# Performance work log

Hardware: AMD Instinct MI355X
Metric: run time of the kernel (lower is better)

Reference implementation:

```python
"""Hybrid autoregressive decoder trunk with DEPTH interleaved layers.

Even layers use a short gated convolution mixer. Odd layers use a mixture of dilated sliding-window attentions. Every token-mixing sub-layer also carries 4 memory cross-attention heads. All head groups of a layer share one combined input projection and one output projection. Each layer is followed by a ConvFFN channel mixer. Every sub-layer is sandwich RMS-normalised, and the post-norm output is added to the residual.

Inputs:
  x          (BATCH, SEQ, D_MODEL) float32   residual stream
  mem        (BATCH, 256, D_MODEL) float32   fixed memory tokens
  positions  (BATCH, SEQ) int32              token positions for rotary
  plus learned parameters (see setup_inputs).
Output: (BATCH, SEQ, D_MODEL).
"""
import jax, jax.numpy as jnp
from jax import lax

D_MODEL = 4096
BATCH = 1
SEQ = 8192
DEPTH = 2

N_MIXERS = 2
HEAD_DIM = 128
N_GROUP_HEADS = D_MODEL // 256
GROUP_WIDTH = N_GROUP_HEADS * HEAD_DIM
DILATED_GROUPS = ((128, 1), (512, 4), (2048, 16))
BLOCK = 128
CONV_WIDTH = 3 * D_MODEL // 4
SHORT_CONV = 3
MEM_TOKENS = 256
MEM_HEADS = 4
MEM_HEAD_DIM = D_MODEL // 16
MEM_WIDTH = MEM_HEADS * MEM_HEAD_DIM
D_FF = 11008
ROPE_THETA = 10000.0
EPS = 1e-6
NEG_INF = -1e30


def rmsnorm(x, g):
    xf = x.astype(jnp.float32)
    y = xf * lax.rsqrt(jnp.mean(xf * xf, axis=-1, keepdims=True) + EPS)
    return (y * g.astype(jnp.float32)).astype(x.dtype)


def causal_dwconv3(u, w):
    up = jnp.pad(u, ((0, 0), (SHORT_CONV - 1, 0), (0, 0)))
    return w[0] * up[:, :-2] + w[1] * up[:, 1:-1] + w[2] * up[:, 2:]


def rope_tables(positions):
    half = HEAD_DIM // 2
    inv_freq = ROPE_THETA ** (-jnp.arange(half, dtype=jnp.float32) * 2.0 / HEAD_DIM)
    ang = positions.astype(jnp.float32)[..., None] * inv_freq
    return jnp.cos(ang)[:, :, None, None, :], jnp.sin(ang)[:, :, None, None, :]


def apply_rope(t, cos, sin):
    tf = t.astype(jnp.float32)
    t1, t2 = jnp.split(tf, 2, axis=-1)
    return jnp.concatenate([t1 * cos - t2 * sin, t2 * cos + t1 * sin], axis=-1).astype(t.dtype)


def memory_attend(q, mem_k, mem_v):
    B, S, _ = q.shape
    qh = q.reshape(B, S, MEM_HEADS, MEM_HEAD_DIM)
    s = jnp.einsum("bshe,bmhe->bhsm", qh, mem_k, preferred_element_type=jnp.float32) * (MEM_HEAD_DIM ** -0.5)
    p = jax.nn.softmax(s, axis=-1).astype(mem_v.dtype)
    o = jnp.einsum("bhsm,bmhe->bshe", p, mem_v)
    return o.reshape(B, S, MEM_WIDTH)


def dilated_window_attention(q, k, v, dilation, steps):
    """Causal dilated sliding window attention.

    Query t attends keys t, t-d, ..., t-steps*d. Keys are gathered by stride: the sequence is split into d residue classes t = m*d + r. Each class is a causal window of `steps` over m, swept in banded blocks (own block + previous block).

    q,k,v (B,S,H,Dh). Returns o (B,S,H,Dh) and log-sum-exp (B,S,H) in float32.
    """
    B, S, H, Dh = q.shape
    L = S // dilation
    nb = -(-L // BLOCK)
    Lp = nb * BLOCK

    def blocks(t):
        t = t.reshape(B, L, dilation, H, Dh)
        t = jnp.pad(t, ((0, 0), (0, Lp - L), (0, 0), (0, 0), (0, 0)))
        return t.reshape(B, nb, BLOCK, dilation, H, Dh)

    def with_prev(t):
        prev = jnp.pad(t, ((0, 0), (1, 0), (0, 0), (0, 0), (0, 0), (0, 0)))[:, :-1]
        return jnp.concatenate([prev, t], axis=2)

    qb = blocks(q)
    kw = with_prev(blocks(k))
    vw = with_prev(blocks(v))
    s = jnp.einsum("bnqrhe,bnkrhe->bnrhqk", qb, kw, preferred_element_type=jnp.float32) * (Dh ** -0.5)
    qi = jnp.arange(BLOCK)[:, None]
    ki = jnp.arange(2 * BLOCK)[None, :]
    back = BLOCK + qi - ki
    blk = jnp.arange(nb)[:, None, None]
    valid = (back >= 0) & (back <= steps) & ((blk > 0) | (ki >= BLOCK))
    s = jnp.where(valid[None, :, None, None], s, NEG_INF)
    m = jnp.max(s, axis=-1, keepdims=True)
    p = jnp.exp(s - m)
    den = jnp.sum(p, axis=-1, keepdims=True)
    o = jnp.einsum("bnrhqk,bnkrhe->bnqrhe", (p / den).astype(v.dtype), vw)
    lse = (m + jnp.log(den))[..., 0]
    o = o.reshape(B, Lp, dilation, H, Dh)[:, :L].reshape(B, S, H, Dh)
    lse = lse.transpose(0, 1, 4, 2, 3).reshape(B, Lp, dilation, H)[:, :L].reshape(B, S, H)
    return o, lse


def short_conv_mixer(xn, w_in, conv_w, w_out, mem_k, mem_v):
    h = xn @ w_in
    b_gate = h[..., :CONV_WIDTH]
    c_gate = h[..., CONV_WIDTH:2 * CONV_WIDTH]
    u = h[..., 2 * CONV_WIDTH:3 * CONV_WIDTH]
    q_mem = h[..., 3 * CONV_WIDTH:]
    y = b_gate * causal_dwconv3(c_gate * u, conv_w)
    y_mem = memory_attend(q_mem, mem_k, mem_v)
    return jnp.concatenate([y, y_mem], axis=-1) @ w_out


def dilated_attention_mixer(xn, w_in, w_out, cos, sin, mem_k, mem_v):
    B, S, _ = xn.shape
    n_self = len(DILATED_GROUPS) * 3 * GROUP_WIDTH
    h = xn @ w_in
    qkv = h[..., :n_self].reshape(B, S, len(DILATED_GROUPS), 3, N_GROUP_HEADS, HEAD_DIM)
    q = apply_rope(qkv[:, :, :, 0], cos, sin)
    k = apply_rope(qkv[:, :, :, 1], cos, sin)
    v = qkv[:, :, :, 2]
    outs, lses = [], []
    for g, (window, dilation) in enumerate(DILATED_GROUPS):
        o, lse = dilated_window_attention(q[:, :, g], k[:, :, g], v[:, :, g], dilation, window // dilation)
        outs.append(o)
        lses.append(lse)
    alpha = jax.nn.softmax(jnp.stack(lses, axis=0), axis=0)
    merged = jnp.sum(alpha[..., None] * jnp.stack(outs, axis=0).astype(jnp.float32), axis=0)
    merged = merged.astype(xn.dtype).reshape(B, S, GROUP_WIDTH)
    y_mem = memory_attend(h[..., n_self:], mem_k, mem_v)
    return jnp.concatenate([merged, y_mem], axis=-1) @ w_out


def conv_ffn(xn, w_gate, w_up, conv_w, w_down):
    g = causal_dwconv3(xn @ w_gate, conv_w)
    return (jax.nn.silu(g) * (xn @ w_up)) @ w_down


def setup_inputs(seed: int = 0) -> dict:
    key = jax.random.key(seed)
    ks = jax.random.split(key, 20)
    f32 = jnp.float32
    n_a = (DEPTH + 1) // 2
    n_b = DEPTH // 2

    def w(k, shape, fan_in):
        return jax.random.normal(k, shape, f32) * (fan_in ** -0.5)

    def gain(k, shape):
        return 1.0 + 0.02 * jax.random.normal(k, shape, f32)

    x = jax.random.normal(ks[0], (BATCH, SEQ, D_MODEL), f32)
    mem = jax.random.normal(ks[1], (BATCH, MEM_TOKENS, D_MODEL), f32)
    offset = jax.random.randint(ks[2], (BATCH, 1), 0, 4096, dtype=jnp.int32)
    positions = offset + jnp.arange(SEQ, dtype=jnp.int32)[None, :]
    n_attn_in = len(DILATED_GROUPS) * 3 * GROUP_WIDTH + MEM_WIDTH
    return {
        "x": x,
        "mem": mem,
        "positions": positions,
        "g_mem": gain(ks[3], (D_MODEL,)),
        "w_mem_kv": w(ks[4], (D_MODEL, 2 * MEM_WIDTH), D_MODEL),
        "g_mix_pre": gain(ks[5], (DEPTH, D_MODEL)),
        "g_mix_post": gain(ks[6], (DEPTH, D_MODEL)),
        "g_ffn_pre": gain(ks[7], (DEPTH, D_MODEL)),
        "g_ffn_post": gain(ks[8], (DEPTH, D_MODEL)),
        "w_conv_in": w(ks[9], (n_a, D_MODEL, 3 * CONV_WIDTH + MEM_WIDTH), D_MODEL),
        "conv_mix_w": w(ks[10], (n_a, SHORT_CONV, CONV_WIDTH), SHORT_CONV),
        "w_conv_out": w(ks[11], (n_a, CONV_WIDTH + MEM_WIDTH, D_MODEL), CONV_WIDTH + MEM_WIDTH),
        "w_attn_in": w(ks[12], (n_b, D_MODEL, n_attn_in), D_MODEL),
        "w_attn_out": w(ks[13], (n_b, GROUP_WIDTH + MEM_WIDTH, D_MODEL), GROUP_WIDTH + MEM_WIDTH),
        "w_ffn_gate": w(ks[14], (DEPTH, D_MODEL, D_FF), D_MODEL),
        "w_ffn_up": w(ks[15], (DEPTH, D_MODEL, D_FF), D_MODEL),
        "conv_ffn_w": w(ks[16], (DEPTH, SHORT_CONV, D_FF), SHORT_CONV),
        "w_ffn_down": w(ks[17], (DEPTH, D_FF, D_MODEL), D_FF),
    }


def reference(x, mem, positions, g_mem, w_mem_kv, g_mix_pre, g_mix_post, g_ffn_pre, g_ffn_post,
              w_conv_in, conv_mix_w, w_conv_out, w_attn_in, w_attn_out,
              w_ffn_gate, w_ffn_up, conv_ffn_w, w_ffn_down):
    B = x.shape[0]
    kv = (rmsnorm(mem, g_mem) @ w_mem_kv).reshape(B, mem.shape[1], 2, MEM_HEADS, MEM_HEAD_DIM)
    mem_k, mem_v = kv[:, :, 0], kv[:, :, 1]
    cos, sin = rope_tables(positions)
    for i in range(DEPTH):
        j = i // N_MIXERS
        xn = rmsnorm(x, g_mix_pre[i])
        if i % N_MIXERS == 0:
            y = short_conv_mixer(xn, w_conv_in[j], conv_mix_w[j], w_conv_out[j], mem_k, mem_v)
        else:
            y = dilated_attention_mixer(xn, w_attn_in[j], w_attn_out[j], cos, sin, mem_k, mem_v)
        x = x + rmsnorm(y, g_mix_post[i])
        xn = rmsnorm(x, g_ffn_pre[i])
        y = conv_ffn(xn, w_ffn_gate[i], w_ffn_up[i], conv_ffn_w[i], w_ffn_down[i])
        x = x + rmsnorm(y, g_ffn_post[i])
    return x
```

## Files before the change

### kernel.hip

```cpp
#include <hip/hip_runtime.h>
#include <cstdio>
#include <cstdint>

#define LAS __attribute__((address_space(3)))
#define GAS __attribute__((address_space(1)))
typedef unsigned short bf16_t;
typedef short bf16x8 __attribute__((ext_vector_type(8)));
typedef short s16x4 __attribute__((ext_vector_type(4)));
typedef float f32x4 __attribute__((ext_vector_type(4)));
typedef unsigned u32x4 __attribute__((ext_vector_type(4)));
typedef unsigned u32x2 __attribute__((ext_vector_type(2)));

constexpr int SEQ = 8192, DM = 4096, DFF = 11008, CW = 3072, MW = 1024, GW = 2048, NMEM = 256, NHEAD = 16, HDIM = 128;
constexpr int N_CI = 3 * CW + MW;
constexpr int N_AI = 9 * GW + MW;
constexpr int N_GU = 2 * DFF;
constexpr int K_CO = CW + MW;
constexpr int K_AO = GW + MW;
constexpr float EPS = 1e-6f;

#ifndef ONE_LAUNCH
#define ONE_LAUNCH 1
#endif
constexpr int NPHASE = 19;
// ... 63 lines not shown
        int wgid = (int)L; { const int q = nwg / NXCD, r = nwg % NXCD, xcd = wgid % NXCD, off = wgid / NXCD; wgid = (xcd < r ? xcd * (q + 1) : r * (q + 1) + (xcd - r) * q) + off; }
        const int nig = WGM * nN, gid = wgid / nig, fm = gid * WGM, gsz = (nM - fm) < WGM ? (nM - fm) : WGM;
        u.pm = fm + ((wgid % nig) % gsz); u.pn = (wgid % nig) / gsz; return true;
    }
    __device__ __forceinline__ void a_ready(const Unit&) const {}
    __device__ __forceinline__ void done(const Unit&) const {}
};

struct EpiStore {
    static constexpr bool PERM = true, AFTER_DRAIN = false;
    bf16_t* O; int ldc;
    __device__ __forceinline__ void operator()(const f32x4 (&acc)[2][2][4][2], const Unit& u, int wr, int wc, int fr, int fq) const {
        const int row0 = u.pm * BM + wr * 64 + fr, col0 = u.pn * BM + wc * 32 + 8 * fq;
#pragma unroll
        for (int ai = 0; ai < 2; ++ai)
#pragma unroll
            for (int m = 0; m < 4; ++m) { bf16_t* rowp = O + (size_t)(row0 + ai * HALF + m * 16) * ldc + col0;
#pragma unroll
                for (int bj = 0; bj < 2; ++bj) { const f32x4 v0 = acc[ai][bj][m][0], v1 = acc[ai][bj][m][1];
                    u32x4 w; w.x = cvt_pk_bf16(v0[0], v0[1]); w.y = cvt_pk_bf16(v0[2], v0[3]); w.z = cvt_pk_bf16(v1[0], v1[1]); w.w = cvt_pk_bf16(v1[2], v1[3]);
                    *(u32x4*)(rowp + bj * HALF) = w; } }
    }
};
struct EpiRope {
    static constexpr bool PERM = true, AFTER_DRAIN = false;
    bf16_t* O; int ldc; const float* cosT; const float* sinT;
    __device__ __forceinline__ void operator()(const f32x4 (&acc)[2][2][4][2], const Unit& u, int wr, int wc, int fr, int fq) const {
        const int colt = u.pn * BM;
        const bool isqk = (colt < 9 * GW) && ((colt % (3 * GW)) < 2 * GW);
        const int row0 = u.pm * BM + wr * 64 + fr;
        if (!isqk) {
            const int col0 = colt + wc * 32 + 8 * fq;
#pragma unroll
            for (int ai = 0; ai < 2; ++ai)
#pragma unroll
                for (int m = 0; m < 4; ++m) { bf16_t* rowp = O + (size_t)(row0 + ai * HALF + m * 16) * ldc + col0;
#pragma unroll
                    for (int bj = 0; bj < 2; ++bj) { const f32x4 v0 = acc[ai][bj][m][0], v1 = acc[ai][bj][m][1];
                        u32x4 w; w.x = cvt_pk_bf16(v0[0], v0[1]); w.y = cvt_pk_bf16(v0[2], v0[3]); w.z = cvt_pk_bf16(v1[0], v1[1]); w.w = cvt_pk_bf16(v1[2], v1[3]);
                        *(u32x4*)(rowp + bj * HALF) = w; } }
        } else {
            const int x0 = wc * 32 + 8 * fq, hh = x0 >> 6, d0 = x0 & 63;
#pragma unroll
            for (int ai = 0; ai < 2; ++ai)
#pragma unroll
                for (int m = 0; m < 4; ++m) { const int row = row0 + ai * HALF + m * 16;
                    const f32x4 c0 = *(const f32x4*)(cosT + (size_t)row * 64 + d0), c1 = *(const f32x4*)(cosT + (size_t)row * 64 + d0 + 4);
                    const f32x4 s0 = *(const f32x4*)(sinT + (size_t)row * 64 + d0), s1 = *(const f32x4*)(sinT + (size_t)row * 64 + d0 + 4);
                    const f32x4 a0 = acc[ai][0][m][0], a1 = acc[ai][0][m][1], b0 = acc[ai][1][m][0], b1 = acc[ai][1][m][1];
                    const f32x4 o10 = a0 * c0 - b0 * s0, o11 = a1 * c1 - b1 * s1, o20 = b0 * c0 + a0 * s0, o21 = b1 * c1 + a1 * s1;
                    bf16_t* rowp = O + (size_t)row * ldc + colt + 128 * hh + d0;
                    u32x4 w; w.x = cvt_pk_bf16(o10[0], o10[1]); w.y = cvt_pk_bf16(o10[2], o10[3]); w.z = cvt_pk_bf16(o11[0], o11[1]); w.w = cvt_pk_bf16(o11[2], o11[3]);
                    *(u32x4*)(rowp) = w;
                    w.x = cvt_pk_bf16(o20[0], o20[1]); w.y = cvt_pk_bf16(o20[2], o20[3]); w.z = cvt_pk_bf16(o21[0], o21[1]); w.w = cvt_pk_bf16(o21[2], o21[3]);
                    *(u32x4*)(rowp + 64) = w;
                    asm volatile("" ::: "memory"); }
        }
    }
};


__device__ __forceinline__ float dpp_ror1(float v) { return __builtin_bit_cast(float, __builtin_amdgcn_update_dpp(0, __builtin_bit_cast(int, v), 0x121, 0xf, 0xf, false)); }
__device__ __forceinline__ float dpp_ror2(float v) { return __builtin_bit_cast(float, __builtin_amdgcn_update_dpp(0, __builtin_bit_cast(int, v), 0x122, 0xf, 0xf, false)); }
struct EpiFfn {
    static constexpr bool PERM = true, AFTER_DRAIN = false;
    bf16_t* ACT; const float* cw; float* HALOG; float* FIRSTG; float* FIRSTU; LAS unsigned char* xl;
    __device__ __forceinline__ void operator()(const f32x4 (&acc)[2][2][4][2], const Unit& u, int wr, int wc, int fr, int fq) const {
        const int ch0 = u.pn * 128 + wc * 32 + 8 * fq;
        LAS f32x4* hl = (LAS f32x4*)xl;
        if (fr >= 14) {
#pragma unroll
            for (int ai = 0; ai < 2; ++ai) { const int idx = ((((ai * 2 + wr) * 4 + wc) * 2 + (fr - 14)) * 4 + fq) * 2; hl[idx] = acc[ai][0][3][0]; hl[idx + 1] = acc[ai][0][3][1]; }
        }
        float w0[8], w1[8], w2[8];
        { const f32x4 a0 = *(const f32x4*)(cw + ch0), a1 = *(const f32x4*)(cw + ch0 + 4), b0 = *(const f32x4*)(cw + DFF + ch0), b1 = *(const f32x4*)(cw + DFF + ch0 + 4), c0 = *(const f32x4*)(cw + 2 * DFF + ch0), c1 = *(const f32x4*)(cw + 2 * DFF + ch0 + 4);
#pragma unroll
          for (int i = 0; i < 4; ++i) { w0[i] = a0[i]; w0[4 + i] = a1[i]; w1[i] = b0[i]; w1[4 + i] = b1[i]; w2[i] = c0[i]; w2[4 + i] = c1[i]; } }
        asm volatile("s_waitcnt lgkmcnt(0)" ::: "memory"); __builtin_amdgcn_s_barrier(); asm volatile("" ::: "memory");
#pragma unroll
        for (int ai = 0; ai < 2; ++ai) {
            const bool ext = (wr == 0 && ai == 0);
            float x14[8], x15[8];
            if (ext) {
#pragma unroll
// ... 269 lines not shown
    }
}
__device__ __forceinline__ void ffn_fix_phase(const float* HALOG, const float* FIRSTG, const float* FIRSTU, const float* cw, bf16_t* ACT, int gtid, int nthreads) {
    constexpr int NC4 = DFF / 4, NIT = 31 * NC4;
    asm volatile("" : "+v"(gtid));
    for (int it = gtid; it < NIT; it += nthreads) {
        const int pm = 1 + it / NC4, c = (it % NC4) * 4;
        const f32x4 gm2 = *(const f32x4*)(HALOG + (size_t)((pm - 1) * 2 + 0) * DFF + c), gm1 = *(const f32x4*)(HALOG + (size_t)((pm - 1) * 2 + 1) * DFF + c);
        const f32x4 g0 = *(const f32x4*)(FIRSTG + (size_t)(pm * 2 + 0) * DFF + c), g1 = *(const f32x4*)(FIRSTG + (size_t)(pm * 2 + 1) * DFF + c);
        const f32x4 u0 = *(const f32x4*)(FIRSTU + (size_t)(pm * 2 + 0) * DFF + c), u1 = *(const f32x4*)(FIRSTU + (size_t)(pm * 2 + 1) * DFF + c);
        const f32x4 w0 = *(const f32x4*)(cw + c), w1 = *(const f32x4*)(cw + DFF + c), w2 = *(const f32x4*)(cw + 2 * DFF + c);
        float o0[4], o1[4];
#pragma unroll
        for (int i = 0; i < 4; ++i) { const float a = w0[i] * gm2[i] + w1[i] * gm1[i] + w2[i] * g0[i], b = w0[i] * gm1[i] + w1[i] * g0[i] + w2[i] * g1[i];
            o0[i] = a / (1.0f + __expf(-a)) * u0[i]; o1[i] = b / (1.0f + __expf(-b)) * u1[i]; }
        u32x2 w; w.x = cvt_pk_bf16(o0[0], o0[1]); w.y = cvt_pk_bf16(o0[2], o0[3]); *(u32x2*)(ACT + (size_t)(256 * pm) * DFF + c) = w;
        w.x = cvt_pk_bf16(o1[0], o1[1]); w.y = cvt_pk_bf16(o1[2], o1[3]); *(u32x2*)(ACT + (size_t)(256 * pm + 1) * DFF + c) = w;
    }
}
__device__ __forceinline__ void merge_phase(const bf16_t* OG  , const float* LSE  , bf16_t* A2  , int gtid, int nthreads) {
    constexpr int NIT = SEQ * (GW / 8);
    asm volatile("" : "+v"(gtid));
    for (int it = gtid; it < NIT; it += nthreads) {
        const int ch = it % (GW / 8), t = it / (GW / 8), hd = ch >> 4;
        const float l0 = LSE[(size_t)(0 * 16 + hd) * SEQ + t];
        const float l1 = LSE[(size_t)(1 * 16 + hd) * SEQ + (t & 3) * (SEQ / 4) + (t >> 2)];
        const float l2 = LSE[(size_t)(2 * 16 + hd) * SEQ + (t & 15) * (SEQ / 16) + (t >> 4)];
        const float mx = fmaxf(l0, fmaxf(l1, l2));
        const float e0 = __expf(l0 - mx), e1 = __expf(l1 - mx), e2 = __expf(l2 - mx), inv = 1.0f / (e0 + e1 + e2);
        float a[8], b[8], c[8], o[8];
        unpack8(*(const u32x4*)(OG + (size_t)t * GW + ch * 8), a); unpack8(*(const u32x4*)(OG + (size_t)(SEQ + t) * GW + ch * 8), b); unpack8(*(const u32x4*)(OG + (size_t)(2 * SEQ + t) * GW + ch * 8), c);
#pragma unroll
        for (int i = 0; i < 8; ++i) o[i] = (e0 * a[i] + e1 * b[i] + e2 * c[i]) * inv;
        *(u32x4*)(A2 + (size_t)t * K_AO + ch * 8) = pack8f(o);
    }
}

template <int HD, int STR>
__device__ __forceinline__ void attn_load_tile(LAS unsigned char* dst, const bf16_t* src, long stride, int valid_from, int tid) {
    constexpr int CPR = HD / 8, PER = 256 * CPR / 512;
    u32x4 v[PER];
#pragma unroll
    for (int j = 0; j < PER; ++j) { const int idx = tid + 512 * j, row = idx / CPR, ch = idx % CPR;
        v[j] = (u32x4){0u, 0u, 0u, 0u}; if (row >= valid_from) v[j] = *(const u32x4*)(src + (long)row * stride + ch * 8); }
#pragma unroll
    for (int j = 0; j < PER; ++j) { const int idx = tid + 512 * j, row = idx / CPR, ch = idx % CPR; *(LAS u32x4*)(dst + row * STR + ch * 16) = v[j]; }
}
template <int HD, int NT, bool DIL>
__device__ __forceinline__ void attn_unit(LAS unsigned char* lds, const bf16_t* Qp, long qstride, const bf16_t* Kp, const bf16_t* Vp, long kvstride, int valid_from,
                                          bf16_t* Op, long ostride, float* lsep, float scale) {
    constexpr int KSTR = HD * 2 + 16, VSTR = HD * 2 + 32, NC = (NT + 1) / 2, NDT = HD / 16, NQC = HD / 32;
    constexpr bool BOTH = (256 * KSTR + 256 * VSTR) <= LDSCTL_OFF;
    const int tid = fresh_tid(), w = __builtin_amdgcn_readfirstlane(tid >> 6), lane = tid & 63, lq = lane & 15, g4 = lane >> 4;
    LAS unsigned char* Kl = lds; LAS unsigned char* Vl = BOTH ? lds + 256 * KSTR : lds;
// ... 46 lines not shown
            s16x4 a0, a1, a2, a3, b0, b1, b2, b3;
#define TRRD(dst, addr, off) asm volatile("ds_read_b64_tr_b16 %0, %1 offset:%2" : "=&v"(dst) : "v"(addr), "i"(off) : "memory")
            if (has1) {
                TRRD(a0, va, (d4 + 0) * 32); TRRD(b0, va, (d4 + 0) * 32 + T1OFF); TRRD(a1, va, (d4 + 1) * 32); TRRD(b1, va, (d4 + 1) * 32 + T1OFF);
                TRRD(a2, va, (d4 + 2) * 32); TRRD(b2, va, (d4 + 2) * 32 + T1OFF); TRRD(a3, va, (d4 + 3) * 32); TRRD(b3, va, (d4 + 3) * 32 + T1OFF);
            } else {
                TRRD(a0, va, (d4 + 0) * 32); TRRD(b0, va, (d4 + 0) * 32); TRRD(a1, va, (d4 + 1) * 32); TRRD(b1, va, (d4 + 1) * 32);
                TRRD(a2, va, (d4 + 2) * 32); TRRD(b2, va, (d4 + 2) * 32); TRRD(a3, va, (d4 + 3) * 32); TRRD(b3, va, (d4 + 3) * 32);
            }
#undef TRRD
            asm volatile("s_waitcnt lgkmcnt(0)" ::: "memory"); __builtin_amdgcn_sched_barrier(0);
            o[d4 + 0] = __builtin_amdgcn_mfma_f32_16x16x32_bf16((bf16x8){a0[0], a0[1], a0[2], a0[3], b0[0], b0[1], b0[2], b0[3]}, pf[cc], o[d4 + 0], 0, 0, 0);
            o[d4 + 1] = __builtin_amdgcn_mfma_f32_16x16x32_bf16((bf16x8){a1[0], a1[1], a1[2], a1[3], b1[0], b1[1], b1[2], b1[3]}, pf[cc], o[d4 + 1], 0, 0, 0);
            o[d4 + 2] = __builtin_amdgcn_mfma_f32_16x16x32_bf16((bf16x8){a2[0], a2[1], a2[2], a2[3], b2[0], b2[1], b2[2], b2[3]}, pf[cc], o[d4 + 2], 0, 0, 0);
            o[d4 + 3] = __builtin_amdgcn_mfma_f32_16x16x32_bf16((bf16x8){a3[0], a3[1], a3[2], a3[3], b3[0], b3[1], b3[2], b3[3]}, pf[cc], o[d4 + 3], 0, 0, 0);
        }
    }
    bf16_t* orow = Op + (long)qi * ostride + 4 * g4;
#pragma unroll
    for (int dt = 0; dt < NDT; ++dt) { u32x2 wv; wv.x = cvt_pk_bf16(o[dt][0] * inv, o[dt][1] * inv); wv.y = cvt_pk_bf16(o[dt][2] * inv, o[dt][3] * inv); *(u32x2*)(orow + 16 * dt) = wv; }
    if (lsep && g4 == 0) lsep[qi] = mx * scale + __logf(sum);
}

struct Args {
    const float* x; const float* mem; const int* pos; const float* g_mem; const float* w_mem_kv; const float* g_mix_pre; const float* g_mix_post; const float* g_ffn_pre; const float* g_ffn_post;
    const float* w_conv_in; const float* conv_mix_w; const float* w_conv_out; const float* w_attn_in; const float* w_attn_out; const float* w_ffn_gate; const float* w_ffn_up; const float* conv_ffn_w; const float* w_ffn_down;
    float* out; unsigned char* ws; int ph_lo, ph_hi;
};

__global__ void __launch_bounds__(512, 2) fwd_kernel(Args a) {
    extern __shared__ __attribute__((aligned(16))) unsigned char lds_raw[];
    LAS unsigned char* lds = (LAS unsigned char*)lds_raw;
    volatile LAS unsigned* MISC = (volatile LAS unsigned*)(lds + LDSCTL_OFF);
    const int tid = threadIdx.x, lane = tid & 63, wave = __builtin_amdgcn_readfirstlane(tid >> 6);
    const int G = gridDim.x, bx = blockIdx.x;
    const int gtid = bx * 512 + tid, nthreads = G * 512, gw = bx * 8 + wave, ngw = G * 8;
    unsigned char* ws = a.ws;
    unsigned* ctl = (unsigned*)(ws + WS_CTL);
    bf16_t* WKV = (bf16_t*)(ws + WS_WKV); bf16_t* WCI = (bf16_t*)(ws + WS_WCI); bf16_t* WCO = (bf16_t*)(ws + WS_WCO); bf16_t* WAI = (bf16_t*)(ws + WS_WAI); bf16_t* WAO = (bf16_t*)(ws + WS_WAO);
    bf16_t* WGU = (bf16_t*)(ws + WS_WGU); bf16_t* WD = (bf16_t*)(ws + WS_WD);
    bf16_t* XN = (bf16_t*)(ws + WS_XN); bf16_t* H = (bf16_t*)(ws + WS_R); bf16_t* GU = (bf16_t*)(ws + WS_R); bf16_t* Y = (bf16_t*)(ws + WS_R);
    bf16_t* ACT = (bf16_t*)(ws + WS_S); bf16_t* A2 = (bf16_t*)(ws + WS_S); bf16_t* OG = (bf16_t*)(ws + WS_S + 64 * MiB);
    bf16_t* MEMN = (bf16_t*)(ws + WS_MEMN); bf16_t* KV = (bf16_t*)(ws + WS_KV); float* COS = (float*)(ws + WS_COS); float* SIN = (float*)(ws + WS_SIN); float* LSE = (float*)(ws + WS_LSE);
    float* HALOG = (float*)(ws + WS_HALOG); float* FIRSTG = (float*)(ws + WS_FIRSTG); float* FIRSTU = (float*)(ws + WS_FIRSTU);

    for (int u = tid; u < (LDS_BYTES - LDSCTL_OFF) / 4; u += 512) ((LAS unsigned*)(lds + LDSCTL_OFF))[u] = 0u;
    __syncthreads();
    XcdBarrier bar; bar.bar = ctl + CW_BAR; bar.x = 0; bar.st = nullptr;
    if (ONE_LAUNCH) bar = xcd_barrier_post(ctl + CW_BAR, MISC + 8);
    const int lo = a.ph_lo, hi = a.ph_hi;
#define IN(k) (lo <= (k) && (k) < hi)
#define SEAM(k) do { if (IN(k) && IN((k) + 1)) xcd_barrier(bar); } while (0)
    constexpr size_t SZ_GU = (size_t)N_GU * DM, SZ_D = (size_t)DM * DFF;

    if (IN(0)) {
        LAS float* scr = (LAS float*)(lds + wave * 16384);
        cvt_matrix<0>(a.w_mem_kv, DM, 2 * MW, WKV, 0, scr, gw, ngw, lane);
        for (int m = gw; m < NMEM; m += ngw) rms_row_to_bf16(a.mem + (size_t)m * DM, a.g_mem, MEMN + (size_t)m * DM, lane);
        for (int m = gw; m < SEQ; m += ngw) rms_row_to_bf16(a.x + (size_t)m * DM, a.g_mix_pre, XN + (size_t)m * DM, lane);
        for (int idx = gtid; idx < SEQ * 64; idx += nthreads) { const int t = idx >> 6, i = idx & 63;
            const float ang = (float)a.pos[t] * INV_FREQ[i];
            const double kq = rint((double)ang * 0.15915494309189535); double r = fma(-kq, 6.283185307179586, (double)ang); r = fma(-kq, 2.4492935982947064e-16, r);
            const float rf = (float)r; COS[idx] = cosf(rf); SIN[idx] = sinf(rf); }
    }
// ... 38 lines not shown
        pg8::gemm_phase<pg8::EpiStore, pg8::StaticOrder, true>(lds, g, S, E);
    }
    SEAM(4);
    if (IN(5)) { for (int m = gw; m < SEQ; m += ngw) norm_res_row(a.x + (size_t)m * DM, Y + (size_t)m * DM, a.g_mix_post, a.g_ffn_pre, a.out + (size_t)m * DM, XN + (size_t)m * DM, lane); }
    SEAM(5);
    if (IN(6)) {
        pg8::Gemm g{XN, WGU, DM, DM, DM}; pg8::StaticOrder S; S.init(SEQ, N_GU, G, bx);
        pg8::EpiFfn E{ACT, a.conv_ffn_w, HALOG, FIRSTG, FIRSTU, lds + RING_BYTES};
        pg8::gemm_phase<pg8::EpiFfn, pg8::StaticOrder, true>(lds, g, S, E);
    }
    SEAM(6);
    if (IN(7)) ffn_fix_phase(HALOG, FIRSTG, FIRSTU, a.conv_ffn_w, ACT, gtid, nthreads);
    SEAM(7);
    if (IN(8)) {
        pg8::Gemm g{ACT, WD, DFF, DFF, DFF}; pg8::StaticOrder S; S.init(SEQ, DM, G, bx);
        pg8::EpiStore E{Y, DM};
        pg8::gemm_phase<pg8::EpiStore, pg8::StaticOrder, true>(lds, g, S, E);
    }
    SEAM(8);
    if (IN(9)) { for (int m = gw; m < SEQ; m += ngw) norm_res_row(a.out + (size_t)m * DM, Y + (size_t)m * DM, a.g_ffn_post, a.g_mix_pre + DM, a.out + (size_t)m * DM, XN + (size_t)m * DM, lane); }
    SEAM(9);
    if (IN(10)) {
        pg8::Gemm g{XN, WAI, DM, DM, DM}; pg8::StaticOrder S; S.init(SEQ, N_AI, G, bx);
        pg8::EpiRope E{H, N_AI, COS, SIN};
        pg8::gemm_phase<pg8::EpiRope, pg8::StaticOrder, true>(lds, g, S, E);
    }
    SEAM(10);
    if (IN(11)) {
        for (int u = bx; u < 3 * 16 * 64; u += G) {
            const int grp = u >> 10, rem = u & 1023, hd = rem >> 6, blk = rem & 63;
            const int dsh = 2 * grp, d = 1 << dsh, nbr = 64 >> dsh, r = blk / nbr, nb = blk % nbr;
            const long ts = (long)d * N_AI;
            const bf16_t* base = H + (size_t)r * N_AI + grp * (3 * GW) + hd * HDIM;
            const long p0 = 128L * nb;
            attn_unit<128, 9, true>(lds, base + p0 * ts, ts, base + GW + (p0 - 128) * ts, base + 2 * GW + (p0 - 128) * ts, ts, nb == 0 ? 128 : 0,
                                    OG + ((size_t)grp * SEQ + r) * GW + hd * HDIM + p0 * (long)d * GW, (long)d * GW,
                                    LSE + (size_t)(grp * 16 + hd) * SEQ + (size_t)r * (SEQ >> dsh) + p0, 0.08838834764831845f);
        }
        for (int u = bx; u < 4 * (SEQ / 128); u += G) { const int hd = u / (SEQ / 128), qb = u % (SEQ / 128);
            attn_unit<256, 16, false>(lds, H + (size_t)(128 * qb) * N_AI + 9 * GW + 256 * hd, N_AI, KV + 256 * hd, KV + MW + 256 * hd, 2 * MW, 0,
                                      A2 + (size_t)(128 * qb) * K_AO + GW + 256 * hd, K_AO, nullptr, 0.0625f); }
    }
    SEAM(11);
    if (IN(12)) merge_phase(OG, LSE, A2, gtid, nthreads);
    SEAM(12);
    if (IN(13)) {
        pg8::Gemm g{A2, WAO, K_AO, K_AO, K_AO}; pg8::StaticOrder S; S.init(SEQ, DM, G, bx);
        pg8::EpiStore E{Y, DM};
        pg8::gemm_phase<pg8::EpiStore, pg8::StaticOrder, true>(lds, g, S, E);
    }
    SEAM(13);
    if (IN(14)) { for (int m = gw; m < SEQ; m += ngw) norm_res_row(a.out + (size_t)m * DM, Y + (size_t)m * DM, a.g_mix_post + DM, a.g_ffn_pre + DM, a.out + (size_t)m * DM, XN + (size_t)m * DM, lane); }
    SEAM(14);
    if (IN(15)) {
        pg8::Gemm g{XN, WGU + SZ_GU, DM, DM, DM}; pg8::StaticOrder S; S.init(SEQ, N_GU, G, bx);
        pg8::EpiFfn E{ACT, a.conv_ffn_w + 3 * DFF, HALOG, FIRSTG, FIRSTU, lds + RING_BYTES};
        pg8::gemm_phase<pg8::EpiFfn, pg8::StaticOrder, true>(lds, g, S, E);
    }
    SEAM(15);
    if (IN(16)) ffn_fix_phase(HALOG, FIRSTG, FIRSTU, a.conv_ffn_w + 3 * DFF, ACT, gtid, nthreads);
    SEAM(16);
    if (IN(17)) {
        pg8::Gemm g{ACT, WD + SZ_D, DFF, DFF, DFF}; pg8::StaticOrder S; S.init(SEQ, DM, G, bx);
// ... 22 lines not shown
    { pg8::Gemm g{ACT, WD, DFF, DFF, DFF}; pg8::StaticOrder S; S.init(SEQ, DM, G, bx);
      pg8::EpiStore E{Y, DM};
      pg8::gemm_phase<pg8::EpiStore, pg8::StaticOrder, true>(lds, g, S, E); }
#elif PROBE == 4
    { pg8::Gemm g{A2, WCO, K_CO, K_CO, K_CO}; pg8::StaticOrder S; S.init(SEQ, DM, G, bx);
      pg8::EpiStore E{Y, DM};
      pg8::gemm_phase<pg8::EpiStore, pg8::StaticOrder, true>(lds, g, S, E); }
#elif PROBE == 40
    { pg8::Gemm g{A2, WCO, K_CO, K_CO, K_CO}; pg8::SameTileOrder S; S.n = 2;
      pg8::EpiStore E{Y, DM};
      pg8::gemm_phase<pg8::EpiStore, pg8::SameTileOrder, true>(lds, g, S, E); }
#elif PROBE == 6
    { pg8::Gemm g{XN, WGU, DM, DM, DM}; pg8::StaticOrder S; S.init(SEQ, N_GU, G, bx);
      pg8::EpiFfn E{ACT, a.conv_ffn_w, HALOG, FIRSTG, FIRSTU, lds + RING_BYTES};
      pg8::gemm_phase<pg8::EpiFfn, pg8::StaticOrder, true>(lds, g, S, E); }
#elif PROBE == 5
    { float* scratch_x = (float*)(ws + WS_S);
      for (int m = gw; m < SEQ; m += ngw) norm_res_row(a.x + (size_t)m * DM, Y + (size_t)m * DM, a.g_mix_post, a.g_ffn_pre, scratch_x + (size_t)m * DM, XN + (size_t)m * DM, lane); }
#elif PROBE == 3
    { for (int u = bx; u < 4 * (SEQ / 128); u += G) { const int hd = u / (SEQ / 128), qb = u % (SEQ / 128);
            attn_unit<256, 16, false>(lds, H + (size_t)(128 * qb) * N_CI + 3 * CW + 256 * hd, N_CI, KV + 256 * hd, KV + MW + 256 * hd, 2 * MW, 0,
                                      A2 + (size_t)(128 * qb) * K_CO + CW + 256 * hd, K_CO, nullptr, 0.0625f); }
        conv_gate_phase(H, a.conv_mix_w, A2, gtid, nthreads); }
#elif PROBE == 11
    { for (int u = bx; u < 3 * 16 * 64; u += G) {
            const int grp = u >> 10, rem = u & 1023, hd = rem >> 6, blk = rem & 63;
            const int dsh = 2 * grp, d = 1 << dsh, nbr = 64 >> dsh, r = blk / nbr, nb = blk % nbr;
            const long ts = (long)d * N_AI;
            const bf16_t* base = H + (size_t)r * N_AI + grp * (3 * GW) + hd * HDIM;
            const long p0 = 128L * nb;
            attn_unit<128, 9, true>(lds, base + p0 * ts, ts, base + GW + (p0 - 128) * ts, base + 2 * GW + (p0 - 128) * ts, ts, nb == 0 ? 128 : 0,
                                    OG + ((size_t)grp * SEQ + r) * GW + hd * HDIM + p0 * (long)d * GW, (long)d * GW,
                                    LSE + (size_t)(grp * 16 + hd) * SEQ + (size_t)r * (SEQ >> dsh) + p0, 0.08838834764831845f);
        } }
#endif
#endif
#undef IN
#undef SEAM
}

extern "C" void kernel_launch(void* const* d_in, const int* in_sizes, int n_in, void* d_out, int out_size, void* d_ws, size_t ws_size, hipStream_t stream) {
    static int grid = 0;
    if (grid == 0) {
        if (n_in != 18 || in_sizes[0] != SEQ * DM || out_size != SEQ * DM || ws_size < WS_END) { fprintf(stderr, "kernel_launch: unexpected shapes (n_in %d, in0 %d, out %d, ws %zu < %zu?)\n", n_in, n_in > 0 ? in_sizes[0] : -1, out_size, ws_size, (size_t)WS_END); grid = -1; return; }
        int dev = 0, cus = 0;
        if (hipGetDevice(&dev) != hipSuccess || hipDeviceGetAttribute(&cus, hipDeviceAttributeMultiprocessorCount, dev) != hipSuccess) { grid = -1; return; }
        if (hipFuncSetAttribute((const void*)fwd_kernel, hipFuncAttributeMaxDynamicSharedMemorySize, LDS_BYTES) != hipSuccess) { fprintf(stderr, "kernel_launch: hipFuncSetAttribute failed\n"); grid = -1; return; }
        int per_cu = 0;
        if (hipOccupancyMaxActiveBlocksPerMultiprocessor(&per_cu, (const void*)fwd_kernel, 512, LDS_BYTES) != hipSuccess || per_cu < 1) fprintf(stderr, "kernel_launch: occupancy query says %d\n", per_cu);
        (void)hipGetLastError();
        grid = cus;
        if (grid < 16) { fprintf(stderr, "kernel_launch: needs >= 16 CUs\n"); grid = -1; return; }
    }
    if (grid < 0) return;
    (void)hipMemsetAsync((char*)d_ws + WS_CTL, 0, CTL_ZERO_BYTES, stream);
    Args a{};
    a.x = (const float*)d_in[0]; a.mem = (const float*)d_in[1]; a.pos = (const int*)d_in[2]; a.g_mem = (const float*)d_in[3]; a.w_mem_kv = (const float*)d_in[4];
// ... 12 lines not shown
```

Measured before the change: 6.759 ms.

## Write attention QKV head-major in dilation order and add specialised dilated attention unit

The attention input projection epilogue now scatters rotated Q, K and V into per-group, per-head contiguous slabs whose rows are permuted by dilation residue, and writes memory queries to a separate buffer. A new specialised dilated-attention unit reads contiguous 128-dim rows through direct global-to-LDS loads and transposed LDS reads, and units are assigned to blocks in contiguous chunks instead of strided. The merge phase reads the head-major outputs. The aim is to replace the old strided gathers over the wide projection output with contiguous accesses; the cost is scattered epilogue writes and more workspace use.

```diff
diff --git a/kernel.hip b/kernel.hip
--- a/kernel.hip
+++ b/kernel.hip
@@ -109,44 +109,54 @@
                     *(u32x4*)(rowp + bj * HALF) = w; } }
     }
 };
-struct EpiRope {
+struct EpiQKV {
     static constexpr bool PERM = true, AFTER_DRAIN = false;
-    bf16_t* O; int ldc; const float* cosT; const float* sinT;
+    bf16_t* QKVL; bf16_t* QM; const float* cosT; const float* sinT;
     __device__ __forceinline__ void operator()(const f32x4 (&acc)[2][2][4][2], const Unit& u, int wr, int wc, int fr, int fq) const {
         const int colt = u.pn * BM;
-        const bool isqk = (colt < 9 * GW) && ((colt % (3 * GW)) < 2 * GW);
         const int row0 = u.pm * BM + wr * 64 + fr;
-        if (!isqk) {
-            const int col0 = colt + wc * 32 + 8 * fq;
+        if (colt >= 9 * GW) {
+            const int col0 = colt - 9 * GW + wc * 32 + 8 * fq;
 #pragma unroll
             for (int ai = 0; ai < 2; ++ai)
 #pragma unroll
-                for (int m = 0; m < 4; ++m) { bf16_t* rowp = O + (size_t)(row0 + ai * HALF + m * 16) * ldc + col0;
+                for (int m = 0; m < 4; ++m) { bf16_t* rowp = QM + (size_t)(row0 + ai * HALF + m * 16) * MW + col0;
 #pragma unroll
                     for (int bj = 0; bj < 2; ++bj) { const f32x4 v0 = acc[ai][bj][m][0], v1 = acc[ai][bj][m][1];
                         u32x4 w; w.x = cvt_pk_bf16(v0[0], v0[1]); w.y = cvt_pk_bf16(v0[2], v0[3]); w.z = cvt_pk_bf16(v1[0], v1[1]); w.w = cvt_pk_bf16(v1[2], v1[3]);
                         *(u32x4*)(rowp + bj * HALF) = w; } }
         } else {
-            const int x0 = wc * 32 + 8 * fq, hh = x0 >> 6, d0 = x0 & 63;
-#pragma unroll
-            for (int ai = 0; ai < 2; ++ai)
-#pragma unroll
-                for (int m = 0; m < 4; ++m) { const int row = row0 + ai * HALF + m * 16;
-                    const f32x4 c0 = *(const f32x4*)(cosT + (size_t)row * 64 + d0), c1 = *(const f32x4*)(cosT + (size_t)row * 64 + d0 + 4);
-                    const f32x4 s0 = *(const f32x4*)(sinT + (size_t)row * 64 + d0), s1 = *(const f32x4*)(sinT + (size_t)row * 64 + d0 + 4);
-                    const f32x4 a0 = acc[ai][0][m][0], a1 = acc[ai][0][m][1], b0 = acc[ai][1][m][0], b1 = acc[ai][1][m][1];
-                    const f32x4 o10 = a0 * c0 - b0 * s0, o11 = a1 * c1 - b1 * s1, o20 = b0 * c0 + a0 * s0, o21 = b1 * c1 + a1 * s1;
-                    bf16_t* rowp = O + (size_t)row * ldc + colt + 128 * hh + d0;
-                    u32x4 w; w.x = cvt_pk_bf16(o10[0], o10[1]); w.y = cvt_pk_bf16(o10[2], o10[3]); w.z = cvt_pk_bf16(o11[0], o11[1]); w.w = cvt_pk_bf16(o11[2], o11[3]);
-                    *(u32x4*)(rowp) = w;
-                    w.x = cvt_pk_bf16(o20[0], o20[1]); w.y = cvt_pk_bf16(o20[2], o20[3]); w.z = cvt_pk_bf16(o21[0], o21[1]); w.w = cvt_pk_bf16(o21[2], o21[3]);
-                    *(u32x4*)(rowp + 64) = w;
-                    asm volatile("" ::: "memory"); }
+            const int g = colt / (3 * GW), rem = colt % (3 * GW), part = rem / GW, hd0 = (rem % GW) / HDIM, dsh = 2 * g, dm1 = (1 << dsh) - 1;
+            bf16_t* slab0 = QKVL + (size_t)((g * 3 + part) * NHEAD + hd0) * SEQ * HDIM;
+            if (part == 2) {
+#pragma unroll
+                for (int ai = 0; ai < 2; ++ai)
+#pragma unroll
+                    for (int m = 0; m < 4; ++m) { const int row = row0 + ai * HALF + m * 16; const int rp = ((row & dm1) << (13 - dsh)) + (row >> dsh);
+#pragma unroll
+                        for (int bj = 0; bj < 2; ++bj) { const f32x4 v0 = acc[ai][bj][m][0], v1 = acc[ai][bj][m][1];
+                            u32x4 w; w.x = cvt_pk_bf16(v0[0], v0[1]); w.y = cvt_pk_bf16(v0[2], v0[3]); w.z = cvt_pk_bf16(v1[0], v1[1]); w.w = cvt_pk_bf16(v1[2], v1[3]);
+                            *(u32x4*)(slab0 + ((size_t)bj * SEQ + rp) * HDIM + wc * 32 + 8 * fq) = w; } }
+            } else {
+                const int x0 = wc * 32 + 8 * fq, hh = x0 >> 6, d0 = x0 & 63;
+#pragma unroll
+                for (int ai = 0; ai < 2; ++ai)
+#pragma unroll
+                    for (int m = 0; m < 4; ++m) { const int row = row0 + ai * HALF + m * 16; const int rp = ((row & dm1) << (13 - dsh)) + (row >> dsh);
+                        const f32x4 c0 = *(const f32x4*)(cosT + (size_t)row * 64 + d0), c1 = *(const f32x4*)(cosT + (size_t)row * 64 + d0 + 4);
+                        const f32x4 s0 = *(const f32x4*)(sinT + (size_t)row * 64 + d0), s1 = *(const f32x4*)(sinT + (size_t)row * 64 + d0 + 4);
+                        const f32x4 a0 = acc[ai][0][m][0], a1 = acc[ai][0][m][1], b0 = acc[ai][1][m][0], b1 = acc[ai][1][m][1];
+                        const f32x4 o10 = a0 * c0 - b0 * s0, o11 = a1 * c1 - b1 * s1, o20 = b0 * c0 + a0 * s0, o21 = b1 * c1 + a1 * s1;
+                        bf16_t* rowp = slab0 + ((size_t)hh * SEQ + rp) * HDIM + d0;
+                        u32x4 w; w.x = cvt_pk_bf16(o10[0], o10[1]); w.y = cvt_pk_bf16(o10[2], o10[3]); w.z = cvt_pk_bf16(o11[0], o11[1]); w.w = cvt_pk_bf16(o11[2], o11[3]);
+                        *(u32x4*)(rowp) = w;
+                        w.x = cvt_pk_bf16(o20[0], o20[1]); w.y = cvt_pk_bf16(o20[2], o20[3]); w.z = cvt_pk_bf16(o21[0], o21[1]); w.w = cvt_pk_bf16(o21[2], o21[3]);
+                        *(u32x4*)(rowp + 64) = w;
+                        asm volatile("" ::: "memory"); }
+            }
         }
     }
 };
-
-
 __device__ __forceinline__ float dpp_ror1(float v) { return __builtin_bit_cast(float, __builtin_amdgcn_update_dpp(0, __builtin_bit_cast(int, v), 0x121, 0xf, 0xf, false)); }
 __device__ __forceinline__ float dpp_ror2(float v) { return __builtin_bit_cast(float, __builtin_amdgcn_update_dpp(0, __builtin_bit_cast(int, v), 0x122, 0xf, 0xf, false)); }
 struct EpiFfn {
@@ -462,14 +472,13 @@
     constexpr int NIT = SEQ * (GW / 8);
     asm volatile("" : "+v"(gtid));
     for (int it = gtid; it < NIT; it += nthreads) {
-        const int ch = it % (GW / 8), t = it / (GW / 8), hd = ch >> 4;
-        const float l0 = LSE[(size_t)(0 * 16 + hd) * SEQ + t];
-        const float l1 = LSE[(size_t)(1 * 16 + hd) * SEQ + (t & 3) * (SEQ / 4) + (t >> 2)];
-        const float l2 = LSE[(size_t)(2 * 16 + hd) * SEQ + (t & 15) * (SEQ / 16) + (t >> 4)];
+        const int ch = it % (GW / 8), t = it / (GW / 8), hd = ch >> 4, d8 = (ch & 15) * 8;
+        const int r0 = t, r1 = (t & 3) * (SEQ / 4) + (t >> 2), r2 = (t & 15) * (SEQ / 16) + (t >> 4);
+        const float l0 = LSE[(size_t)(0 * 16 + hd) * SEQ + r0], l1 = LSE[(size_t)(1 * 16 + hd) * SEQ + r1], l2 = LSE[(size_t)(2 * 16 + hd) * SEQ + r2];
         const float mx = fmaxf(l0, fmaxf(l1, l2));
         const float e0 = __expf(l0 - mx), e1 = __expf(l1 - mx), e2 = __expf(l2 - mx), inv = 1.0f / (e0 + e1 + e2);
         float a[8], b[8], c[8], o[8];
-        unpack8(*(const u32x4*)(OG + (size_t)t * GW + ch * 8), a); unpack8(*(const u32x4*)(OG + (size_t)(SEQ + t) * GW + ch * 8), b); unpack8(*(const u32x4*)(OG + (size_t)(2 * SEQ + t) * GW + ch * 8), c);
+        unpack8(*(const u32x4*)(OG + ((size_t)(0 * 16 + hd) * SEQ + r0) * HDIM + d8), a); unpack8(*(const u32x4*)(OG + ((size_t)(1 * 16 + hd) * SEQ + r1) * HDIM + d8), b); unpack8(*(const u32x4*)(OG + ((size_t)(2 * 16 + hd) * SEQ + r2) * HDIM + d8), c);
 #pragma unroll
         for (int i = 0; i < 8; ++i) o[i] = (e0 * a[i] + e1 * b[i] + e2 * c[i]) * inv;
         *(u32x4*)(A2 + (size_t)t * K_AO + ch * 8) = pack8f(o);
@@ -562,6 +571,85 @@
     if (lsep && g4 == 0) lsep[qi] = mx * scale + __logf(sum);
 }
 
+
+__device__ __forceinline__ void attn_dil_unit(LAS unsigned char* lds, const bf16_t* Qs, const bf16_t* Ks, const bf16_t* Vs, int valid_from, bf16_t* Os, float* lsep, float scale) {
+    constexpr int NT = 9, NC = 5, NDT = 8;
+    const int tid = fresh_tid(), w = __builtin_amdgcn_readfirstlane(tid >> 6), lane = tid & 63, lq = lane & 15, g4 = lane >> 4;
+    LAS unsigned char* Kl = lds; LAS unsigned char* Vl = lds + 65536;
+    __syncthreads();
+#pragma unroll
+    for (int i = 0; i < 8; ++i) { const int row = 32 * w + 4 * i + g4;
+        __builtin_amdgcn_global_load_lds((const unsigned*)(Ks + (size_t)row * HDIM + ((lq ^ (row & 15)) << 3)), (LAS unsigned*)(Kl + (w * 8 + i) * 1024), 16, 0, 0);
+        __builtin_amdgcn_global_load_lds((const unsigned*)(Vs + (size_t)row * HDIM + ((lq ^ ((row & 7) << 1)) << 3)), (LAS unsigned*)(Vl + (w * 8 + i) * 1024), 16, 0, 0); }
+    bf16x8 qf[4];
+#pragma unroll
+    for (int c = 0; c < 4; ++c) qf[c] = *(const bf16x8*)(Qs + (size_t)(16 * w + lq) * HDIM + 32 * c + 8 * g4);
+    asm volatile("s_waitcnt vmcnt(0)" ::: "memory");
+    __syncthreads();
+    f32x4 s[NT];
+    { unsigned ko[4];
+#pragma unroll
+      for (int c = 0; c < 4; ++c) ko[c] = (unsigned)(((4 * c + g4) ^ lq) << 4);
+      const LAS unsigned char* kb = Kl + (16 * w + lq) * 256;
+#pragma unroll
+      for (int j = 0; j < NT; ++j) { s[j] = (f32x4){0.f, 0.f, 0.f, 0.f};
+#pragma unroll
+        for (int c = 0; c < 4; ++c) { const bf16x8 kf = *(const LAS bf16x8*)(kb + j * 4096 + ko[c]); s[j] = __builtin_amdgcn_mfma_f32_16x16x32_bf16(kf, qf[c], s[j], 0, 0, 0); } } }
+    const float NEG = -__builtin_inff();
+    float mx = NEG;
+    const int qi = 16 * w + lq;
+#pragma unroll
+    for (int j = 0; j < NT; ++j)
+#pragma unroll
+        for (int e = 0; e < 4; ++e) { const int kr = 16 * (w + j) + 4 * g4 + e; const bool ok = (kr >= qi) && (kr <= qi + 128) && (kr >= valid_from); s[j][e] = ok ? s[j][e] : NEG; mx = fmaxf(mx, s[j][e]); }
+    mx = fmaxf(mx, __shfl_xor(mx, 16)); mx = fmaxf(mx, __shfl_xor(mx, 32));
+    const float c2 = scale * 1.4426950408889634f, mb = -mx * c2; float sum = 0.f;
+#pragma unroll
+    for (int j = 0; j < NT; ++j)
+#pragma unroll
+        for (int e = 0; e < 4; ++e) { const float p = __builtin_amdgcn_exp2f(fmaf(s[j][e], c2, mb)); s[j][e] = p; sum += p; }
+    sum += __shfl_xor(sum, 16); sum += __shfl_xor(sum, 32);
+    const float inv = 1.0f / sum;
+    bf16x8 pf[NC];
+#pragma unroll
+    for (int cc = 0; cc < NC; ++cc) { u32x4 wv; wv.x = cvt_pk_bf16(s[2 * cc][0], s[2 * cc][1]); wv.y = cvt_pk_bf16(s[2 * cc][2], s[2 * cc][3]);
+        if (2 * cc + 1 < NT) { wv.z = cvt_pk_bf16(s[(2 * cc + 1) % NT][0], s[(2 * cc + 1) % NT][1]); wv.w = cvt_pk_bf16(s[(2 * cc + 1) % NT][2], s[(2 * cc + 1) % NT][3]); } else { wv.z = 0u; wv.w = 0u; }
+        pf[cc] = __builtin_bit_cast(bf16x8, wv); }
+    f32x4 o[NDT];
+#pragma unroll
+    for (int dt = 0; dt < NDT; ++dt) o[dt] = (f32x4){0.f, 0.f, 0.f, 0.f};
+    const int q4 = lq >> 2, p4 = lq & 3, kx = ((4 * g4 + q4) & 7) << 5;
+    const unsigned vb = (unsigned)(size_t)Vl + (unsigned)((16 * w + 4 * g4 + q4) * 256 + ((p4 >> 1) << 4) + ((p4 & 1) << 3));
+    unsigned va[NDT];
+#pragma unroll
+    for (int dt = 0; dt < NDT; ++dt) va[dt] = vb + (unsigned)((dt << 5) ^ kx);
+#define TRRD(dst, addr, off) asm volatile("ds_read_b64_tr_b16 %0, %1 offset:%2" : "=&v"(dst) : "v"(addr), "i"(off) : "memory")
+#pragma unroll
+    for (int cc = 0; cc < NC; ++cc) {
+        const int o0 = cc * 32 * 256, o1 = (2 * cc + 1 < NT) ? o0 + 16 * 256 : o0;
+#pragma unroll
+        for (int d4 = 0; d4 < NDT; d4 += 4) {
+            s16x4 a0, a1, a2, a3, b0, b1, b2, b3;
+            if (cc == 0) { TRRD(a0, va[d4 + 0], 0 * 8192); TRRD(b0, va[d4 + 0], 0 * 8192 + 4096); TRRD(a1, va[d4 + 1], 0 * 8192); TRRD(b1, va[d4 + 1], 0 * 8192 + 4096); TRRD(a2, va[d4 + 2], 0 * 8192); TRRD(b2, va[d4 + 2], 0 * 8192 + 4096); TRRD(a3, va[d4 + 3], 0 * 8192); TRRD(b3, va[d4 + 3], 0 * 8192 + 4096); }
+            if (cc == 1) { TRRD(a0, va[d4 + 0], 1 * 8192); TRRD(b0, va[d4 + 0], 1 * 8192 + 4096); TRRD(a1, va[d4 + 1], 1 * 8192); TRRD(b1, va[d4 + 1], 1 * 8192 + 4096); TRRD(a2, va[d4 + 2], 1 * 8192); TRRD(b2, va[d4 + 2], 1 * 8192 + 4096); TRRD(a3, va[d4 + 3], 1 * 8192); TRRD(b3, va[d4 + 3], 1 * 8192 + 4096); }
+            if (cc == 2) { TRRD(a0, va[d4 + 0], 2 * 8192); TRRD(b0, va[d4 + 0], 2 * 8192 + 4096); TRRD(a1, va[d4 + 1], 2 * 8192); TRRD(b1, va[d4 + 1], 2 * 8192 + 4096); TRRD(a2, va[d4 + 2], 2 * 8192); TRRD(b2, va[d4 + 2], 2 * 8192 + 4096); TRRD(a3, va[d4 + 3], 2 * 8192); TRRD(b3, va[d4 + 3], 2 * 8192 + 4096); }
+            if (cc == 3) { TRRD(a0, va[d4 + 0], 3 * 8192); TRRD(b0, va[d4 + 0], 3 * 8192 + 4096); TRRD(a1, va[d4 + 1], 3 * 8192); TRRD(b1, va[d4 + 1], 3 * 8192 + 4096); TRRD(a2, va[d4 + 2], 3 * 8192); TRRD(b2, va[d4 + 2], 3 * 8192 + 4096); TRRD(a3, va[d4 + 3], 3 * 8192); TRRD(b3, va[d4 + 3], 3 * 8192 + 4096); }
+            if (cc == 4) { TRRD(a0, va[d4 + 0], 4 * 8192); TRRD(b0, va[d4 + 0], 4 * 8192); TRRD(a1, va[d4 + 1], 4 * 8192); TRRD(b1, va[d4 + 1], 4 * 8192); TRRD(a2, va[d4 + 2], 4 * 8192); TRRD(b2, va[d4 + 2], 4 * 8192); TRRD(a3, va[d4 + 3], 4 * 8192); TRRD(b3, va[d4 + 3], 4 * 8192); }
+            (void)o0; (void)o1;
+            asm volatile("s_waitcnt lgkmcnt(0)" ::: "memory"); __builtin_amdgcn_sched_barrier(0);
+            o[d4 + 0] = __builtin_amdgcn_mfma_f32_16x16x32_bf16((bf16x8){a0[0], a0[1], a0[2], a0[3], b0[0], b0[1], b0[2], b0[3]}, pf[cc], o[d4 + 0], 0, 0, 0);
+            o[d4 + 1] = __builtin_amdgcn_mfma_f32_16x16x32_bf16((bf16x8){a1[0], a1[1], a1[2], a1[3], b1[0], b1[1], b1[2], b1[3]}, pf[cc], o[d4 + 1], 0, 0, 0);
+            o[d4 + 2] = __builtin_amdgcn_mfma_f32_16x16x32_bf16((bf16x8){a2[0], a2[1], a2[2], a2[3], b2[0], b2[1], b2[2], b2[3]}, pf[cc], o[d4 + 2], 0, 0, 0);
+            o[d4 + 3] = __builtin_amdgcn_mfma_f32_16x16x32_bf16((bf16x8){a3[0], a3[1], a3[2], a3[3], b3[0], b3[1], b3[2], b3[3]}, pf[cc], o[d4 + 3], 0, 0, 0);
+        }
+    }
+#undef TRRD
+    bf16_t* orow = Os + (size_t)qi * HDIM + 4 * g4;
+#pragma unroll
+    for (int dt = 0; dt < NDT; ++dt) { u32x2 wv; wv.x = cvt_pk_bf16(o[dt][0] * inv, o[dt][1] * inv); wv.y = cvt_pk_bf16(o[dt][2] * inv, o[dt][3] * inv); *(u32x2*)(orow + 16 * dt) = wv; }
+    if (g4 == 0) lsep[qi] = mx * scale + __logf(sum);
+}
+
 struct Args {
     const float* x; const float* mem; const int* pos; const float* g_mem; const float* w_mem_kv; const float* g_mix_pre; const float* g_mix_post; const float* g_ffn_pre; const float* g_ffn_post;
     const float* w_conv_in; const float* conv_mix_w; const float* w_conv_out; const float* w_attn_in; const float* w_attn_out; const float* w_ffn_gate; const float* w_ffn_up; const float* conv_ffn_w; const float* w_ffn_down;
@@ -580,6 +668,7 @@
     bf16_t* WKV = (bf16_t*)(ws + WS_WKV); bf16_t* WCI = (bf16_t*)(ws + WS_WCI); bf16_t* WCO = (bf16_t*)(ws + WS_WCO); bf16_t* WAI = (bf16_t*)(ws + WS_WAI); bf16_t* WAO = (bf16_t*)(ws + WS_WAO);
     bf16_t* WGU = (bf16_t*)(ws + WS_WGU); bf16_t* WD = (bf16_t*)(ws + WS_WD);
     bf16_t* XN = (bf16_t*)(ws + WS_XN); bf16_t* H = (bf16_t*)(ws + WS_R); bf16_t* GU = (bf16_t*)(ws + WS_R); bf16_t* Y = (bf16_t*)(ws + WS_R);
+    bf16_t* QKVL = (bf16_t*)(ws + WS_R); bf16_t* QM = (bf16_t*)(ws + WS_R + 288 * MiB);
     bf16_t* ACT = (bf16_t*)(ws + WS_S); bf16_t* A2 = (bf16_t*)(ws + WS_S); bf16_t* OG = (bf16_t*)(ws + WS_S + 64 * MiB);
     bf16_t* MEMN = (bf16_t*)(ws + WS_MEMN); bf16_t* KV = (bf16_t*)(ws + WS_KV); float* COS = (float*)(ws + WS_COS); float* SIN = (float*)(ws + WS_SIN); float* LSE = (float*)(ws + WS_LSE);
     float* HALOG = (float*)(ws + WS_HALOG); float* FIRSTG = (float*)(ws + WS_FIRSTG); float* FIRSTU = (float*)(ws + WS_FIRSTU);
@@ -664,23 +753,24 @@
     SEAM(9);
     if (IN(10)) {
         pg8::Gemm g{XN, WAI, DM, DM, DM}; pg8::StaticOrder S; S.init(SEQ, N_AI, G, bx);
-        pg8::EpiRope E{H, N_AI, COS, SIN};
-        pg8::gemm_phase<pg8::EpiRope, pg8::StaticOrder, true>(lds, g, S, E);
+        pg8::EpiQKV E{QKVL, QM, COS, SIN};
+        pg8::gemm_phase<pg8::EpiQKV, pg8::StaticOrder, true>(lds, g, S, E);
     }
     SEAM(10);
     if (IN(11)) {
-        for (int u = bx; u < 3 * 16 * 64; u += G) {
+        const int per = (3 * 16 * 64 + G - 1) / G;
+        for (int k = 0; k < per; ++k) {
+            const int u = bx * per + k; if (u >= 3 * 16 * 64) break;
             const int grp = u >> 10, rem = u & 1023, hd = rem >> 6, blk = rem & 63;
-            const int dsh = 2 * grp, d = 1 << dsh, nbr = 64 >> dsh, r = blk / nbr, nb = blk % nbr;
-            const long ts = (long)d * N_AI;
-            const bf16_t* base = H + (size_t)r * N_AI + grp * (3 * GW) + hd * HDIM;
-            const long p0 = 128L * nb;
-            attn_unit<128, 9, true>(lds, base + p0 * ts, ts, base + GW + (p0 - 128) * ts, base + 2 * GW + (p0 - 128) * ts, ts, nb == 0 ? 128 : 0,
-                                    OG + ((size_t)grp * SEQ + r) * GW + hd * HDIM + p0 * (long)d * GW, (long)d * GW,
-                                    LSE + (size_t)(grp * 16 + hd) * SEQ + (size_t)r * (SEQ >> dsh) + p0, 0.08838834764831845f);
+            const int dsh = 2 * grp, nbr = 64 >> dsh, r = blk / nbr, nb = blk % nbr;
+            const size_t rowq = (size_t)r * (SEQ >> dsh) + 128 * nb;
+            const bf16_t* qs = QKVL + ((size_t)((grp * 3 + 0) * NHEAD + hd) * SEQ + rowq) * HDIM;
+            const bf16_t* ks = QKVL + ((size_t)((grp * 3 + 1) * NHEAD + hd) * SEQ + rowq) * HDIM - 128 * HDIM;
+            const bf16_t* vs = QKVL + ((size_t)((grp * 3 + 2) * NHEAD + hd) * SEQ + rowq) * HDIM - 128 * HDIM;
+            attn_dil_unit(lds, qs, ks, vs, nb == 0 ? 128 : 0, OG + ((size_t)(grp * NHEAD + hd) * SEQ + rowq) * HDIM, LSE + (size_t)(grp * NHEAD + hd) * SEQ + rowq, 0.08838834764831845f);
         }
         for (int u = bx; u < 4 * (SEQ / 128); u += G) { const int hd = u / (SEQ / 128), qb = u % (SEQ / 128);
-            attn_unit<256, 16, false>(lds, H + (size_t)(128 * qb) * N_AI + 9 * GW + 256 * hd, N_AI, KV + 256 * hd, KV + MW + 256 * hd, 2 * MW, 0,
+            attn_unit<256, 16, false>(lds, QM + (size_t)(128 * qb) * MW + 256 * hd, MW, KV + 256 * hd, KV + MW + 256 * hd, 2 * MW, 0,
                                       A2 + (size_t)(128 * qb) * K_AO + GW + 256 * hd, K_AO, nullptr, 0.0625f); }
     }
     SEAM(11);
@@ -749,17 +839,6 @@
             attn_unit<256, 16, false>(lds, H + (size_t)(128 * qb) * N_CI + 3 * CW + 256 * hd, N_CI, KV + 256 * hd, KV + MW + 256 * hd, 2 * MW, 0,
                                       A2 + (size_t)(128 * qb) * K_CO + CW + 256 * hd, K_CO, nullptr, 0.0625f); }
         conv_gate_phase(H, a.conv_mix_w, A2, gtid, nthreads); }
-#elif PROBE == 11
-    { for (int u = bx; u < 3 * 16 * 64; u += G) {
-            const int grp = u >> 10, rem = u & 1023, hd = rem >> 6, blk = rem & 63;
-            const int dsh = 2 * grp, d = 1 << dsh, nbr = 64 >> dsh, r = blk / nbr, nb = blk % nbr;
-            const long ts = (long)d * N_AI;
-            const bf16_t* base = H + (size_t)r * N_AI + grp * (3 * GW) + hd * HDIM;
-            const long p0 = 128L * nb;
-            attn_unit<128, 9, true>(lds, base + p0 * ts, ts, base + GW + (p0 - 128) * ts, base + 2 * GW + (p0 - 128) * ts, ts, nb == 0 ? 128 : 0,
-                                    OG + ((size_t)grp * SEQ + r) * GW + hd * HDIM + p0 * (long)d * GW, (long)d * GW,
-                                    LSE + (size_t)(grp * 16 + hd) * SEQ + (size_t)r * (SEQ >> dsh) + p0, 0.08838834764831845f);
-        } }
 #endif
 #endif
 #undef IN
```

After: 6.669 ms. Within noise of the previous version (-1.3%).
